# Optimization experiments

Hardware: AMD Instinct MI355X
Metric: run time of the kernel (lower is better)

## Reference

```python
import jax, jax.numpy as jnp
from jax import lax
import numpy as np

D_MODEL = 1024
BATCH = 4
SEQ = 8192
DEPTH = 4
DEC_BATCH = 32
DEC_SEQ = 16
PAST_LEN = 2048

CHUNK = 64
Q_BLOCK = 128
SB_BLOCK = 128
A_HEADS = 4
A_NOPE = 64
A_ROPE = 32
A_V = 128
A_KV_RANK = 256
ROPE_THETA = 10000.0
B_HEADS = 4
B_HEAD_DIM = 64
FORGET_BIAS_INIT = 2.0
C_HEADS = 4
C_HEAD_DIM = 64

A_WIDTH = A_HEADS * A_V
B_WIDTH = B_HEADS * B_HEAD_DIM
C_WIDTH = C_HEADS * C_HEAD_DIM
D_MIX = A_WIDTH + B_WIDTH + C_WIDTH
A_SCALE = (A_NOPE + A_ROPE) ** -0.5
B_SCALE = B_HEAD_DIM ** -0.5
C_SCALE = C_HEAD_DIM ** -0.5
IN_SIZES = (A_HEADS * A_NOPE, A_HEADS * A_ROPE, A_KV_RANK, A_ROPE,
            B_WIDTH, B_WIDTH, B_WIDTH, B_HEADS,
            C_WIDTH, C_WIDTH, C_WIDTH, D_MIX)
IN_COLS = int(sum(IN_SIZES))
IN_SPLITS = tuple(int(v) for v in np.cumsum(IN_SIZES)[:-1])
GROUP_SPLITS = (A_WIDTH, A_WIDTH + B_WIDTH)
NORM_EPS = 1e-6
NEG_INF = -1e30


def rmsnorm(x, g):
    xf = x.astype(jnp.float32)
    y = xf * lax.rsqrt(jnp.mean(xf * xf, axis=-1, keepdims=True) + NORM_EPS)
    return (y * g.astype(jnp.float32)).astype(x.dtype)


def rope(x, pos):
    half = x.shape[-1] // 2
    inv = ROPE_THETA ** (-jnp.arange(half, dtype=jnp.float32) / half)
    ang = pos.astype(jnp.float32)[:, None] * inv[None, :]
    ang = ang.reshape((ang.shape[0],) + (1,) * (x.ndim - 3) + (half,))
    cos, sin = jnp.cos(ang), jnp.sin(ang)
    xf = x.astype(jnp.float32)
    x1, x2 = xf[..., :half], xf[..., half:]
    return jnp.concatenate([x1 * cos - x2 * sin, x1 * sin + x2 * cos], axis=-1).astype(x.dtype)


def exclusive_suffix_sum(lk):
    L = lk.shape[-1]
    nk = -(-L // SB_BLOCK)
    pad = nk * SB_BLOCK - L
    lkp = jnp.pad(lk, ((0, 0), (0, 0), (0, 0), (0, pad))).reshape(lk.shape[:3] + (nk, SB_BLOCK))
    idx = jnp.arange(SB_BLOCK)
    tri = (idx[:, None] > idx[None, :]).astype(lk.dtype)
    within = jnp.einsum('bhqnj,js->bhqns', lkp, tri)
    bidx = jnp.arange(nk)
    btri = (bidx[:, None] > bidx[None, :]).astype(lk.dtype)
    later = jnp.einsum('bhqm,mn->bhqn', jnp.sum(lkp, axis=-1), btri)
    return (within + later[..., None]).reshape(lk.shape[:3] + (nk * SB_BLOCK,))[..., :L]


def project(h, pos, w_in, kv_norm, forget_bias):
    B, T, _ = h.shape
    (a_qn, a_qr, a_ckv, a_kr, b_q, b_k, b_v, b_f,
     c_q, c_k, c_v, gate) = jnp.split(h @ w_in, IN_SPLITS, axis=-1)
    a_qn = a_qn.reshape(B, T, A_HEADS, A_NOPE)
    a_qr = rope(a_qr.reshape(B, T, A_HEADS, A_ROPE), pos)
    a_ckv = rmsnorm(a_ckv, kv_norm)
    a_kr = rope(a_kr, pos)
    b_q = b_q.reshape(B, T, B_HEADS, B_HEAD_DIM)
    b_k = b_k.reshape(B, T, B_HEADS, B_HEAD_DIM)
    b_v = b_v.reshape(B, T, B_HEADS, B_HEAD_DIM)
    b_logf = jax.nn.log_sigmoid(b_f.astype(jnp.float32) + forget_bias.astype(jnp.float32))
    c_q = c_q.reshape(B, T, C_HEADS, C_HEAD_DIM)
    c_k = c_k.reshape(B, T, C_HEADS, C_HEAD_DIM)
    c_v = c_v.reshape(B, T, C_HEADS, C_HEAD_DIM)
    return (a_qn, a_qr, a_ckv, a_kr, b_q, b_k, b_v, b_logf, c_q, c_k, c_v, gate)


def attend_block(queries, keys, q_pos, k_pos):
    a_qn, a_qr, b_q, b_Fq, c_q = queries
    a_k, a_kr, a_v, b_k, b_v, b_Fk, c_k, c_v = keys
    B, Tq = a_qn.shape[0], a_qn.shape[1]
    s = (jnp.einsum('bqhd,bkhd->bhqk', a_qn, a_k)
         + jnp.einsum('bqhr,bkr->bhqk', a_qr, a_kr)).astype(jnp.float32)
    chunk_ok = (k_pos[None, :] // CHUNK) <= (q_pos[:, None] // CHUNK)
    p = jax.nn.softmax(jnp.where(chunk_ok, s, NEG_INF), axis=-1)
    o_a = jnp.einsum('bhqk,bkhd->bqhd', p.astype(a_v.dtype), a_v)
    causal = k_pos[None, :] <= q_pos[:, None]
    decay = jnp.transpose(b_Fq, (0, 2, 1))[:, :, :, None] - jnp.transpose(b_Fk, (0, 2, 1))[:, :, None, :]
    s = jnp.einsum('bqhd,bkhd->bhqk', b_q, b_k).astype(jnp.float32) + decay
    p = jax.nn.softmax(jnp.where(causal, s, NEG_INF), axis=-1)
    o_b = jnp.einsum('bhqk,bkhd->bqhd', p.astype(b_v.dtype), b_v)
    strict = k_pos[None, :] < q_pos[:, None]
    z = jnp.einsum('bqhd,bkhd->bhqk', c_q, c_k).astype(jnp.float32)
    log_keep = jnp.where(strict, jax.nn.log_sigmoid(-z), 0.0)
    log_after = exclusive_suffix_sum(log_keep)
    w = jnp.exp(jnp.where(strict, z + log_keep + log_after, NEG_INF))
    o_c = jnp.einsum('bhqk,bkhd->bqhd', w.astype(c_v.dtype), c_v)
    return jnp.concatenate([o_a.reshape(B, Tq, A_WIDTH), o_b.reshape(B, Tq, B_WIDTH),
                            o_c.reshape(B, Tq, C_WIDTH)], axis=-1)


def merge_groups(o, gate, out_norm, w_out):
    oa, ob, oc = jnp.split(o, GROUP_SPLITS, axis=-1)
    ga, gb, gc = jnp.split(out_norm, GROUP_SPLITS, axis=-1)
    normed = jnp.concatenate([rmsnorm(oa, ga), rmsnorm(ob, gb), rmsnorm(oc, gc)], axis=-1)
    return (normed * jax.nn.silu(gate)) @ w_out


def layer(x, pos, past, norm_pre, norm_post, w_in, kv_norm, w_uk, w_uv, forget_bias, out_norm, w_out):
    B, T, _ = x.shape
    h = rmsnorm(x, norm_pre)
    (a_qn, a_qr, a_ckv, a_kr, b_q, b_k, b_v, b_logf,
     c_q, c_k, c_v, gate) = project(h, pos, w_in, kv_norm, forget_bias)
    rows = (a_ckv, a_kr, b_k, b_v, b_logf, c_k, c_v)
    if past is None:
        full = rows
        k_pos = pos
    else:
        full = tuple(jnp.concatenate([pc.astype(r.dtype), r], axis=1) for pc, r in zip(past, rows))
        k_pos = jnp.arange(full[0].shape[1], dtype=jnp.int32)
    f_ckv, f_kr, f_bk, f_bv, f_logf, f_ck, f_cv = full
    a_k = jnp.einsum('bkr,rhd->bkhd', f_ckv, w_uk)
    a_v = jnp.einsum('bkr,rhd->bkhd', f_ckv, w_uv)
    F = lax.cumsum(f_logf.astype(jnp.float32), axis=1)
    Fq = F[:, F.shape[1] - T:]
    keys = (a_k, f_kr, a_v, f_bk, f_bv, F, f_ck, f_cv)
    queries = (a_qn * A_SCALE, a_qr * A_SCALE, b_q * B_SCALE, Fq, c_q * C_SCALE)
    if past is None:
        outs = []
        for i in range(T // Q_BLOCK):
            q0, q1 = i * Q_BLOCK, (i + 1) * Q_BLOCK
            outs.append(attend_block(tuple(t[:, q0:q1] for t in queries),
                                     tuple(t[:, :q1] for t in keys), pos[q0:q1], k_pos[:q1]))
        o = jnp.concatenate(outs, axis=1)
    else:
        o = attend_block(queries, keys, pos, k_pos)
    y = merge_groups(o, gate, out_norm, w_out)
    return x + rmsnorm(y, norm_post), rows


def setup_inputs(seed: int = 0) -> dict:
    key = jax.random.key(seed)
    ks = jax.random.split(key, 20)
    f32 = jnp.float32
    nrm = lambda k, shape, scale=1.0: scale * jax.random.normal(k, shape, f32)
    return {
        'x_prompt': nrm(ks[0], (BATCH, SEQ, D_MODEL)),
        'x_sample': nrm(ks[1], (DEC_BATCH, DEC_SEQ, D_MODEL)),
        'cache_mla_ckv': nrm(ks[2], (DEPTH, DEC_BATCH, PAST_LEN, A_KV_RANK)),
        'cache_mla_kpe': nrm(ks[3], (DEPTH, DEC_BATCH, PAST_LEN, A_ROPE)),
        'cache_fox_k': nrm(ks[4], (DEPTH, DEC_BATCH, PAST_LEN, B_HEADS, B_HEAD_DIM)),
        'cache_fox_v': nrm(ks[5], (DEPTH, DEC_BATCH, PAST_LEN, B_HEADS, B_HEAD_DIM)),
        'cache_fox_logf': jax.nn.log_sigmoid(FORGET_BIAS_INIT + nrm(ks[6], (DEPTH, DEC_BATCH, PAST_LEN, B_HEADS))),
        'cache_sb_k': nrm(ks[7], (DEPTH, DEC_BATCH, PAST_LEN, C_HEADS, C_HEAD_DIM)),
        'cache_sb_v': nrm(ks[8], (DEPTH, DEC_BATCH, PAST_LEN, C_HEADS, C_HEAD_DIM)),
        'norm_pre': 1.0 + nrm(ks[9], (DEPTH, D_MODEL), 0.05),
        'norm_post': 1.0 + nrm(ks[10], (DEPTH, D_MODEL), 0.05),
        'w_in': nrm(ks[11], (DEPTH, D_MODEL, IN_COLS), D_MODEL ** -0.5),
        'mla_kv_norm': 1.0 + nrm(ks[12], (DEPTH, A_KV_RANK), 0.05),
        'mla_w_uk': nrm(ks[13], (DEPTH, A_KV_RANK, A_HEADS, A_NOPE), A_KV_RANK ** -0.5),
        'mla_w_uv': nrm(ks[14], (DEPTH, A_KV_RANK, A_HEADS, A_V), A_KV_RANK ** -0.5),
        'fox_forget_bias': FORGET_BIAS_INIT + nrm(ks[15], (DEPTH, B_HEADS), 0.1),
        'out_norm': 1.0 + nrm(ks[16], (DEPTH, D_MIX), 0.05),
        'w_out': nrm(ks[17], (DEPTH, D_MIX, D_MODEL), D_MIX ** -0.5),
    }


def reference(x_prompt, x_sample, cache_mla_ckv, cache_mla_kpe, cache_fox_k, cache_fox_v,
              cache_fox_logf, cache_sb_k, cache_sb_v, norm_pre, norm_post, w_in, mla_kv_norm,
              mla_w_uk, mla_w_uv, fox_forget_bias, out_norm, w_out):
    past_len = cache_mla_ckv.shape[2]
    pos_p = jnp.arange(x_prompt.shape[1], dtype=jnp.int32)
    pos_s = past_len + jnp.arange(x_sample.shape[1], dtype=jnp.int32)
    xp, xs = x_prompt, x_sample
    rows_p, rows_s = [], []
    for l in range(DEPTH):
        wl = (norm_pre[l], norm_post[l], w_in[l], mla_kv_norm[l], mla_w_uk[l], mla_w_uv[l],
              fox_forget_bias[l], out_norm[l], w_out[l])
        xp, rp = layer(xp, pos_p, None, *wl)
        past = (cache_mla_ckv[l], cache_mla_kpe[l], cache_fox_k[l], cache_fox_v[l],
                cache_fox_logf[l], cache_sb_k[l], cache_sb_v[l])
        xs, rs = layer(xs, pos_s, past, *wl)
        rows_p.append(rp)
        rows_s.append(rs)
    st = lambda rows, i: jnp.stack([r[i] for r in rows], axis=0)
    return (xp, xs,
            st(rows_p, 0), st(rows_p, 1), st(rows_p, 2), st(rows_p, 3), st(rows_p, 4), st(rows_p, 5), st(rows_p, 6),
            st(rows_s, 0), st(rows_s, 1), st(rows_s, 2), st(rows_s, 3), st(rows_s, 4), st(rows_s, 5), st(rows_s, 6))
```

## Files before the change

kernel.hip:

```cpp
#include <hip/hip_runtime.h>
#include <cstdio>
#include <cstdint>
namespace pg8 {
#define PG8_LAS __attribute__((address_space(3)))
typedef unsigned short bf16_t;
typedef short bf16x8 __attribute__((ext_vector_type(8)));
typedef float f32x4 __attribute__((ext_vector_type(4)));
typedef unsigned u32x4 __attribute__((ext_vector_type(4)));
constexpr int BM = 256, BK = 64, HALF = 128, HTB = HALF * BK * 2  , STAGE_BYTES = 8 * HTB, NXCD = 8, WGM = 8;

__host__ __device__ __forceinline__ int lds_byte(int r, int c) { const int st = (r >> 4) * 2 + (c >> 5), rr = r & 15, cc = c & 31, ob = rr * 64 + cc * 2; return st * 1024 + (ob ^ (((ob >> 9) & 1) << 5)); }
__host__ __device__ __forceinline__ void stage_rc(int b, int& R, int& C) { const int st = b / 1024, sb = b % 1024, swz = sb ^ (((sb >> 9) & 1) << 5); R = (st >> 1) * 16 + swz / 64; C = (st & 1) * 32 + (swz % 64) / 2; }
__host__ __device__ __forceinline__ int perm32(int rho) { const int n = rho >> 4, i = rho & 15; return 8 * (i >> 2) + 4 * n + (i & 3); }

struct Unit { int pm, pn; };
struct Gemm { const bf16_t* A; const bf16_t* Bt; int M, N, K; };

struct StaticOrder {
    int nM, nN, nwg, G, c;
    __host__ __device__ void init(int M, int N, int G_, int c_) { nM = M / BM; nN = N / BM; nwg = nM * nN; G = G_; c = c_; }
    __host__ __device__ bool next(int i, Unit& u) const {
        const long L = (long)i * G + c; if (L >= nwg) return false;
        int wgid = (int)L; { const int q = nwg / NXCD, r = nwg % NXCD, xcd = wgid % NXCD, off = wgid / NXCD; wgid = (xcd < r ? xcd * (q + 1) : r * (q + 1) + (xcd - r) * q) + off; }
        const int nig = WGM * nN, gid = wgid / nig, fm = gid * WGM, gsz = (nM - fm) < WGM ? (nM - fm) : WGM;
        u.pm = fm + ((wgid % nig) % gsz); u.pn = (wgid % nig) / gsz; return true;
    }
    __device__ __forceinline__ void a_ready(const Unit&) const {}
    __device__ __forceinline__ void done(const Unit&) const {}
};

__device__ __forceinline__ unsigned cvt_pk_bf16(float lo, float hi) { unsigned r; asm volatile("v_cvt_pk_bf16_f32 %0, %1, %2" : "=v"(r) : "v"(lo), "v"(hi)); return r; }
typedef float f32x2 __attribute__((ext_vector_type(2)));
template <class Epi, class Sched, bool ALIGN_EPI = false, bool SP2 = false>
__device__ __forceinline__ void gemm_phase(PG8_LAS unsigned char* lds, const Gemm g, const Sched& S, const Epi& E) {
    int tid_ = threadIdx.x; asm volatile("" : "+v"(tid_));
    const int tid = tid_, wid = __builtin_amdgcn_readfirstlane(tid >> 6), lane = tid & 63, wr = wid >> 2, wc = wid & 3, fr = lane & 15, fq = lane >> 4;
    const int K = g.K, nt = K / BK;
    unsigned voffA[2], voffB[2];
#pragma unroll
    for (int i = 0; i < 2; ++i) { int R, C; stage_rc(tid * 16 + i * 8192, R, C); const int Rb = Epi::PERM ? ((R & ~31) + perm32(R & 31)) : R;
        voffA[i] = (unsigned)(R * K + C) * 2u; voffB[i] = (unsigned)(Rb * K + C) * 2u; }
    const size_t kstep = (size_t)(BK * 2);
    const size_t hstep = (size_t)HALF * K * 2;
    const size_t tstep = 2 * hstep;
    const unsigned ldsw = (unsigned)wid * 1024u;
    const int aoff = lds_byte(wr * 64 + fr, fq * 8), boff = lds_byte(wc * 32 + fr, fq * 8);
#define PG8_SA(b, h) (((b) * 2 + (h)) * HTB)
#define PG8_SB(b, h) ((4 + (b) * 2 + (h)) * HTB)
#define PG8_STAGE(bufoff, gbase, voff) do { _Pragma("unroll") for (int _i = 0; _i < 2; ++_i) \
        __builtin_amdgcn_global_load_lds((const unsigned*)((const char*)(gbase) + (voff)[_i]), (PG8_LAS unsigned*)(lds + (bufoff) + ldsw + _i * 8192), 16, 0, 0); } while (0)
#define PG8_LDA(dst, b, h) do { _Pragma("unroll") for (int m = 0; m < 4; ++m) _Pragma("unroll") for (int k = 0; k < 2; ++k) dst[m][k] = *(const PG8_LAS bf16x8*)(lds + PG8_SA(b, h) + aoff + m * 2048 + k * 1024); } while (0)
#define PG8_LDB(dst, b, h) do { _Pragma("unroll") for (int n = 0; n < 2; ++n) _Pragma("unroll") for (int k = 0; k < 2; ++k) dst[n][k] = *(const PG8_LAS bf16x8*)(lds + PG8_SB(b, h) + boff + n * 2048 + k * 1024); } while (0)
#define PG8_MMA(ai, bj, At, Bt) do { __builtin_amdgcn_s_setprio(1); _Pragma("unroll") for (int m = 0; m < 4; ++m) _Pragma("unroll") for (int n = 0; n < 2; ++n) _Pragma("unroll") for (int k = 0; k < 2; ++k) \
        acc[ai][bj][m][n] = __builtin_amdgcn_mfma_f32_16x16x32_bf16(Bt[n][k], At[m][k], acc[ai][bj][m][n], 0, 0, 0); __builtin_amdgcn_s_setprio(0); } while (0)
#define PG8_WAIT_V(n) asm volatile("s_waitcnt vmcnt(" #n ")" ::: "memory")
#define PG8_WAIT_L(n) asm volatile("s_waitcnt lgkmcnt(" #n ")" ::: "memory")
#define PG8_BAR __builtin_amdgcn_s_barrier()
#define PG8_SCHED __builtin_amdgcn_sched_barrier(0)
    Unit cur, nxt; int ui = 0;
    if (!S.next(0, cur)) return;
    f32x4 acc[2][2][4][2];
#pragma unroll
    for (int a = 0; a < 2; ++a)
#pragma unroll
        for (int b = 0; b < 2; ++b)
#pragma unroll
            for (int m = 0; m < 4; ++m)
#pragma unroll
                for (int n = 0; n < 2; ++n) acc[a][b][m][n] = (f32x4){0.f, 0.f, 0.f, 0.f};
    bf16x8 At[4][2], B0[2][2], B1[2][2];
    const char* cA = (const char*)g.A + (size_t)cur.pm * tstep; const char* cB = (const char*)g.Bt + (size_t)cur.pn * tstep;
    S.a_ready(cur);
    if constexpr (Epi::MID) E.prep(cur, 0, tid);
    if constexpr (SP2) {
        PG8_STAGE(PG8_SB(0, 0), cB, voffB); PG8_STAGE(PG8_SB(0, 1), cB + hstep, voffB); PG8_STAGE(PG8_SA(0, 0), cA, voffA); PG8_STAGE(PG8_SA(0, 1), cA + hstep, voffA);
        if (wr == 1) PG8_BAR;
        PG8_WAIT_V(2); PG8_BAR;
        PG8_STAGE(PG8_SB(1, 0), cB + kstep, voffB); PG8_STAGE(PG8_SA(1, 0), cA + kstep, voffA); PG8_STAGE(PG8_SB(1, 1), cB + hstep + kstep, voffB);
        PG8_WAIT_V(6); PG8_BAR;
    } else {
        PG8_STAGE(PG8_SB(0, 0), cB, voffB); PG8_STAGE(PG8_SA(0, 0), cA, voffA); PG8_STAGE(PG8_SB(0, 1), cB + hstep, voffB); PG8_STAGE(PG8_SA(0, 1), cA + hstep, voffA);
        if (wr == 1) PG8_BAR;
        PG8_WAIT_V(4); PG8_BAR;
        PG8_STAGE(PG8_SB(1, 0), cB + kstep, voffB); PG8_STAGE(PG8_SA(1, 0), cA + kstep, voffA); PG8_STAGE(PG8_SB(1, 1), cB + hstep + kstep, voffB);
        PG8_WAIT_V(6); PG8_BAR;
    }
    for (;;) {
        const bool has_next = S.next(ui + 1, nxt);
        const char* nA = has_next ? (const char*)g.A + (size_t)nxt.pm * tstep : cA; const char* nB = has_next ? (const char*)g.Bt + (size_t)nxt.pn * tstep : cB;
        for (int t = 0; t < nt; t += 2) {
            if constexpr (Epi::MID) { if (t == Epi::MID_T0 || t == Epi::MID_T1) E.mid(acc, ui & 1, t == Epi::MID_T0 ? 0 : 1, wr, fr); }
            const bool last = (t == nt - 2);
            const char* a1 = cA + (size_t)(t + 1) * kstep;
            const char* a2 = last ? nA : cA + (size_t)(t + 2) * kstep; const char* b2 = last ? nB : cB + (size_t)(t + 2) * kstep;
            const char* a3 = a2 + kstep; const char* b3 = b2 + kstep;
            if (last && has_next) S.a_ready(nxt);
            if constexpr (SP2) {
            PG8_LDB(B0, 0, 0); PG8_LDB(B1, 0, 1); PG8_SCHED; PG8_LDA(At, 0, 0); PG8_STAGE(PG8_SA(1, 1), a1 + hstep, voffA);
            PG8_WAIT_V(8); PG8_WAIT_L(0); PG8_BAR; PG8_MMA(0, 0, At, B0); PG8_MMA(0, 1, At, B1); PG8_BAR; PG8_SCHED;
            PG8_LDA(At, 0, 1); PG8_STAGE(PG8_SB(0, 0), b2, voffB); PG8_STAGE(PG8_SB(0, 1), b2 + hstep, voffB); PG8_STAGE(PG8_SA(0, 0), a2, voffA);
            PG8_WAIT_V(8); PG8_WAIT_L(0); PG8_BAR; PG8_MMA(1, 0, At, B0); PG8_MMA(1, 1, At, B1); PG8_BAR; PG8_SCHED;
            PG8_LDB(B0, 1, 0); PG8_LDB(B1, 1, 1); PG8_SCHED; PG8_LDA(At, 1, 0); PG8_STAGE(PG8_SA(0, 1), a2 + hstep, voffA);
            PG8_WAIT_V(8); PG8_WAIT_L(0); PG8_BAR; PG8_MMA(0, 0, At, B0); PG8_MMA(0, 1, At, B1); PG8_BAR; PG8_SCHED;
            PG8_LDA(At, 1, 1); PG8_STAGE(PG8_SB(1, 0), b3, voffB); PG8_STAGE(PG8_SB(1, 1), b3 + hstep, voffB); PG8_STAGE(PG8_SA(1, 0), a3, voffA);
            PG8_WAIT_V(8); PG8_WAIT_L(0); PG8_BAR; PG8_MMA(1, 0, At, B0); PG8_MMA(1, 1, At, B1); PG8_BAR; PG8_SCHED;
            } else {
            PG8_LDB(B0, 0, 0); PG8_SCHED; PG8_LDA(At, 0, 0); PG8_STAGE(PG8_SA(1, 1), a1 + hstep, voffA);
            PG8_WAIT_L(8); PG8_BAR; PG8_WAIT_L(0); PG8_MMA(0, 0, At, B0); PG8_BAR; PG8_SCHED;
            PG8_LDB(B1, 0, 1); PG8_STAGE(PG8_SB(0, 0), b2, voffB);
            PG8_BAR; PG8_WAIT_L(0); PG8_MMA(0, 1, At, B1); PG8_BAR;
            PG8_LDA(At, 0, 1); PG8_STAGE(PG8_SA(0, 0), a2, voffA);
            PG8_BAR; PG8_WAIT_L(0); PG8_MMA(1, 0, At, B0); PG8_BAR; PG8_SCHED;
            PG8_STAGE(PG8_SB(0, 1), b2 + hstep, voffB);
// ... 62 lines not shown
    volatile LAS unsigned* st;
};

__device__ __forceinline__ XcdBarrier xcd_barrier_post(unsigned* bar, volatile LAS unsigned* st) {
    XcdBarrier b; b.bar = bar; b.x = xb_xcc_id(); b.st = st;
    if (threadIdx.x == 0) (void)xb_add(&bar[XB_XCNT(b.x)], 1u);
    return b;
}
__device__ __forceinline__ void xcd_barrier_complete(unsigned* bar, unsigned x, unsigned& nloc, unsigned& nx) {
    const unsigned G = gridDim.x * gridDim.y * gridDim.z;
    unsigned sum, cnt, mine, sp = 0u;
    for (;;) {
        sum = 0u; cnt = 0u; mine = 0u;
#pragma unroll
        for (unsigned j = 0; j < 16; ++j) { const unsigned c = xb_ld(&bar[XB_XCNT(j)]); sum += c; cnt += (c > 0u) ? 1u : 0u; mine = (j == x) ? c : mine; }
        if (sum == G) break;
        __builtin_amdgcn_s_sleep(1);
        if ((++sp & 255u) == 0u) { if (xb_ld(&bar[XB_TMO])) break; if (sp > XB_SPIN_CAP) { atomicAdd(&bar[XB_TMO], 1u); break; } }
    }
    nloc = mine > 0u ? mine : 1u; nx = cnt > 0u ? cnt : 1u;
}

__device__ __forceinline__ void xcd_barrier(const XcdBarrier& b) {
    asm volatile("s_waitcnt vmcnt(0)" ::: "memory");
    __syncthreads();
    if (threadIdx.x == 0) {
        unsigned* bar = b.bar;
        __builtin_amdgcn_s_waitcnt(0);
        unsigned nloc = b.st[0], nx = b.st[1];
        if (nloc == 0u) { xcd_barrier_complete(bar, b.x, nloc, nx); b.st[0] = nloc; b.st[1] = nx; }
        const unsigned old = xb_add(&bar[XB_XSUB(b.x)], 1u);
        const unsigned gen = old / nloc;
        if (old + 1u == (gen + 1u) * nloc) {
            __builtin_amdgcn_fence(__ATOMIC_RELEASE, "agent");
            asm volatile("s_waitcnt vmcnt(0)" ::: "memory");
            const unsigned og = xb_add(&bar[XB_TOP], 1u);
            const unsigned tg = og / nx;
            if (og + 1u == (tg + 1u) * nx) xb_add(&bar[XB_TOPGEN], 1u);
            else XB_SPIN(xb_ld(&bar[XB_TOPGEN]) == tg, bar);
            __builtin_amdgcn_fence(__ATOMIC_ACQUIRE, "agent");
            xb_add(&bar[XB_XGEN(b.x)], 1u);
            asm volatile("s_waitcnt vmcnt(0)" ::: "memory");
        } else {
            XB_SPIN(xb_ld(&bar[XB_XGEN(b.x)]) == gen, bar);
            __builtin_amdgcn_fence(__ATOMIC_ACQUIRE, "agent");
            asm volatile("s_waitcnt vmcnt(0)" ::: "memory");
        }
    }
    __syncthreads();
}

constexpr int D = 1024, NL = 4;
constexpr int PB = 4, PT = 8192, MP = PB * PT;
constexpr int SBN = 32, STN = 16, PAST = 2048, MS = SBN * STN;
constexpr int M = MP + MS;
constexpr int SKEYS = PAST + STN;
constexpr int SPITCH = 2112;
constexpr int KROWS = MP + SBN * SPITCH;
constexpr int M3 = M + SBN * PAST;
constexpr int NIN = 3236, NINP = 3328;
constexpr float EPS = 1e-6f;
constexpr float LOG2E = 1.4426950408889634f;
constexpr float EXIT_LOG2 = -40.0f;
constexpr float QA_SC = 0.10206207261596575f * LOG2E, QB_SC = 0.125f * LOG2E, QC_SC = 0.125f * LOG2E;

constexpr size_t O_YP = 0, O_YS = O_YP + (size_t)MP * D, O_PCKV = O_YS + (size_t)MS * D, O_PKPE = O_PCKV + (size_t)NL * MP * 256, O_PFK = O_PKPE + (size_t)NL * MP * 32,
                 O_PFV = O_PFK + (size_t)NL * MP * 256, O_PLF = O_PFV + (size_t)NL * MP * 256, O_PSK = O_PLF + (size_t)NL * MP * 4, O_PSV = O_PSK + (size_t)NL * MP * 256,
                 O_SCKV = O_PSV + (size_t)NL * MP * 256, O_SKPE = O_SCKV + (size_t)NL * MS * 256, O_SFK = O_SKPE + (size_t)NL * MS * 32, O_SFV = O_SFK + (size_t)NL * MS * 256,
                 O_SLF = O_SFV + (size_t)NL * MS * 256, O_SSK = O_SLF + (size_t)NL * MS * 4, O_SSV = O_SSK + (size_t)NL * MS * 256, O_END = O_SSV + (size_t)NL * MS * 256;
static_assert(O_END == 209264640ull, "output size");

constexpr size_t MiB = 1u << 20;
constexpr size_t WS_CTL = 0, CTL_ZERO_BYTES = 1 * MiB;
constexpr size_t WS_ROPE = 1 * MiB, WS_WIN = 2 * MiB, WS_WUKV = 28 * MiB, WS_WOUT = 30 * MiB, WS_XN = 38 * MiB, WS_QA = 103 * MiB, WS_QB = 128 * MiB, WS_QC = 145 * MiB,
                 WS_GATE = 162 * MiB, WS_OP = 227 * MiB, WS_Y = 292 * MiB, WS_CKVB = 357 * MiB, WS_KA = 406 * MiB, WS_KR = 455 * MiB, WS_VA = 462 * MiB, WS_KB = 560 * MiB,
                 WS_VB = 609 * MiB, WS_KC = 658 * MiB, WS_VC = 707 * MiB, WS_LOGF = 756 * MiB, WS_FB = 758 * MiB, WS_SS = 760 * MiB, WS_KR2 = 762 * MiB, WS_RSTD = 769 * MiB, WS_END = 770 * MiB;
static_assert(WS_WIN + (size_t)NL * NINP * D * 2 <= WS_WUKV && WS_WUKV + (size_t)NL * 768 * 256 * 2 <= WS_WOUT && WS_WOUT + (size_t)NL * D * D * 2 <= WS_XN, "ws map 1");
static_assert(WS_XN + (size_t)M * D * 2 <= WS_QA && WS_QA + (size_t)(M + 64) * 384 * 2 <= WS_QB && WS_QB + (size_t)(M + 64) * 256 * 2 <= WS_QC && WS_QC + (size_t)(M + 64) * 256 * 2 <= WS_GATE, "ws map 2");
static_assert(WS_GATE + (size_t)M * D * 2 <= WS_OP && WS_OP + (size_t)M * D * 2 <= WS_Y && WS_Y + (size_t)M * D * 2 <= WS_CKVB && WS_CKVB + (size_t)M3 * 256 * 2 <= WS_KA, "ws map 3");
static_assert(WS_KA + (size_t)KROWS * 256 * 2 <= WS_KR && WS_KR + (size_t)KROWS * 32 * 2 <= WS_VA && WS_VA + (size_t)KROWS * 512 * 2 <= WS_KB && WS_KB + (size_t)KROWS * 256 * 2 <= WS_VB, "ws map 4");
static_assert(WS_VB + (size_t)KROWS * 256 * 2 <= WS_KC && WS_KC + (size_t)KROWS * 256 * 2 <= WS_VC && WS_VC + (size_t)KROWS * 256 * 2 <= WS_LOGF && WS_LOGF + (size_t)KROWS * 16 <= WS_FB && WS_FB + (size_t)KROWS * 16 <= WS_SS && WS_SS + (size_t)M * 48 <= WS_END, "ws map 5");
constexpr int CW_QUEUE = 64;
constexpr int CW_XQ = 1024;
constexpr int CW_KMAX = 512;
constexpr int CW_BAR = 4096;
constexpr int RING_BYTES = 131072, MISC_OFF = RING_BYTES, PTR_OFF = RING_BYTES + 256, SCR_OFF = RING_BYTES + 512, LDS_BYTES = 147456;

typedef unsigned short bf16_t;
typedef short bf16x8 __attribute__((ext_vector_type(8)));
typedef short s16x4 __attribute__((ext_vector_type(4)));
typedef float f32x4 __attribute__((ext_vector_type(4)));
typedef float f32x16 __attribute__((ext_vector_type(16)));
typedef unsigned u32x4 __attribute__((ext_vector_type(4)));
typedef unsigned u32x2 __attribute__((ext_vector_type(2)));
typedef float f32x2_t __attribute__((ext_vector_type(2)));
typedef __bf16 bf16x2_t __attribute__((ext_vector_type(2)));
__device__ __forceinline__ unsigned cvtpk(float lo, float hi) { f32x2_t v = {lo, hi}; bf16x2_t b = __builtin_convertvector(v, bf16x2_t); return __builtin_bit_cast(unsigned, b); }
__device__ __forceinline__ float bf_lo(unsigned w) { return __uint_as_float(w << 16); }
__device__ __forceinline__ float bf_hi(unsigned w) { return __uint_as_float(w & 0xffff0000u); }
__device__ __forceinline__ float wave_sum(float v) {
#pragma unroll
    for (int o = 1; o < 64; o <<= 1) v += __shfl_xor(v, o);
    return v;
}
__device__ __forceinline__ float half_swap_sum(float v) { auto rr = __builtin_amdgcn_permlane32_swap(__float_as_uint(v), __float_as_uint(v), false, false); return __uint_as_float(rr[0]) + __uint_as_float(rr[1]); }
__device__ __forceinline__ float half_swap_max(float v) { auto rr = __builtin_amdgcn_permlane32_swap(__float_as_uint(v), __float_as_uint(v), false, false); return fmaxf(__uint_as_float(rr[0]), __uint_as_float(rr[1])); }
__device__ __forceinline__ int fresh_tid() { int t = threadIdx.x; asm volatile("" : "+v"(t)); return t; }
__device__ __forceinline__ size_t kr_off(int l) { return (l & 1) ? WS_KR2 : WS_KR; }
__device__ __forceinline__ int krow_of(int m) { return m < MP ? m : MP + ((m - MP) >> 4) * SPITCH + PAST + ((m - MP) & 15); }
__device__ __forceinline__ int pos_of(int m) { return m < MP ? (m & (PT - 1)) : PAST + ((m - MP) & 15); }
__device__ __forceinline__ float* rows_out(float* out, size_t off_p, size_t off_s, int l, int m, int W) {
    return m < MP ? out + off_p + ((size_t)l * MP + m) * W : out + off_s + ((size_t)l * MS + (m - MP)) * W;
}

struct Params { const float* in[18]; float* out; unsigned char* ws; int ph_lo, ph_hi; };
__device__ __forceinline__ const float* inp(LAS unsigned char* lds, int i) {
    const unsigned long long v = ((const LAS unsigned long long*)(lds + PTR_OFF))[i];
    const unsigned lo = __builtin_amdgcn_readfirstlane((unsigned)v), hi = __builtin_amdgcn_readfirstlane((unsigned)(v >> 32));
    return (const float*)(const GAS float*)(((unsigned long long)hi << 32) | lo);
}
#define WSP(T, off) ((T*)(ws + (off)))

__device__ __forceinline__ int win_logical_col(int n) {
    const int tile = n >> 8, c = n & 255;
    switch (tile) {
        case 0: return c;
        case 1: { const int blk = c >> 5, p = c & 31, e = 16 * ((p >> 2) & 1) + 4 * (p >> 3) + (p & 3);
                  if (blk < 4) return 256 + 32 * blk + e; if (blk == 4) return 640 + e; if (blk == 5 && p < 4) return 1440 + p; return -1; }
        case 2: return 384 + c;
        case 3: return 672 + c;
        case 4: return 928 + c;
        case 5: return 1184 + c;
        case 6: return 1444 + c;
        case 7: return 1700 + c;
        case 8: return 1956 + c;
        default: return 2212 + 256 * (tile - 9) + c;
    }
}
__device__ __forceinline__ void p0_item(unsigned char* ws, LAS unsigned char* lds, int kind, int l, int item, LAS float* scr, int lane) {
    const int K = kind == 1 ? 256 : 1024, N = kind == 0 ? NINP : kind == 1 ? 768 : 1024;
    const int nblk = N / 32, kb = item / nblk, nb = item % nblk, k0 = 64 * kb, n0 = 32 * nb;
    const int n = n0 + (lane & 31);
    const float* src; int ld; int col;
    if (kind == 0) { src = inp(lds, 11) + (size_t)l * D * NIN; ld = NIN; col = win_logical_col(n); }
    else if (kind == 1) { if (n < 256) { src = inp(lds, 13) + (size_t)l * 256 * 256; ld = 256; col = n; } else { src = inp(lds, 14) + (size_t)l * 256 * 512; ld = 512; col = n - 256; } }
    else { src = inp(lds, 17) + (size_t)l * D * D; ld = D; col = n; }
    const float* gain = kind == 0 ? inp(lds, 9) + l * D : kind == 2 ? inp(lds, 16) + l * D : nullptr;
#pragma unroll 8
    for (int i = 0; i < 32; ++i) { const int kk = 2 * i + (lane >> 5); float v = 0.f;
        if (col >= 0) { v = src[(size_t)(k0 + kk) * ld + col]; if (gain) v *= gain[k0 + kk]; }
        scr[kk * 33 + (lane & 31)] = v; }
    asm volatile("s_waitcnt lgkmcnt(0)" ::: "memory");
    bf16_t* WT = (bf16_t*)(ws + (kind == 0 ? WS_WIN + (size_t)l * NINP * D * 2 : kind == 1 ? WS_WUKV + (size_t)l * 768 * 256 * 2 : WS_WOUT + (size_t)l * D * D * 2));
    const int c = lane & 7;
#pragma unroll
    for (int j = 0; j < 4; ++j) { const int nn = (lane >> 3) + 8 * j; const LAS float* s = scr + (8 * c) * 33 + nn;
        u32x4 o; o.x = cvtpk(s[0 * 33], s[1 * 33]); o.y = cvtpk(s[2 * 33], s[3 * 33]); o.z = cvtpk(s[4 * 33], s[5 * 33]); o.w = cvtpk(s[6 * 33], s[7 * 33]);
        *(u32x4*)(WT + (size_t)(n0 + nn) * K + k0 + 8 * c) = o; }
    asm volatile("s_waitcnt lgkmcnt(0)" ::: "memory");
}
__device__ __forceinline__ void p0_prologue(unsigned char* ws, LAS unsigned char* lds) {
    const int tid = fresh_tid(), lane = tid & 63, wid = __builtin_amdgcn_readfirstlane(tid >> 6);
    LAS float* scr = (LAS float*)(lds + wid * 16384);
    const int gw = blockIdx.x * 8 + wid, NGW = gridDim.x * 8;
    constexpr int I0 = 16 * (NINP / 32), I1 = 4 * 24, I2 = 16 * 32, IL = I0 + I1 + I2;
    for (int it = gw; it < IL; it += NGW) {
// ... 770 lines not shown
        const int kb0 = 32 * (t) + 8 * hh;                                          \
        const bool need_mask = ((t) == NT - 1); \
        if (TYPE != 2) { \
            if (TYPE == 1) {     \
                _Pragma("unroll") for (int i = 0; i < 16; ++i) { const float f = __shfl(i < 8 ? fk0 : fk1, (lane & 32) | (i & 7)); s0[i] -= f; } } \
            if (need_mask) { \
                _Pragma("unroll") for (int i = 0; i < 16; ++i) { const int k0 = kb0 + 16 * (i >> 3) + (i & 7); const bool ok = TYPE == 0 ? (k0 < SKEYS) : (k0 <= qpos); s0[i] = ok ? s0[i] : -INFINITY; } } \
            float rm = s0[0]; \
            _Pragma("unroll") for (int i = 1; i < 16; ++i) rm = fmaxf(rm, s0[i]); \
            rm = half_swap_max(rm); \
            const bool first = ((t) == NT - 1); \
            if (first || __any(rm > 8.0f)) { \
                const float dl = first ? rm : fmaxf(rm, 0.f); \
                mrun += dl; \
                _Pragma("unroll") for (int i = 0; i < 16; ++i) s0[i] -= dl; \
                const float cin = (TYPE == 1 ? fq : 0.f) - mrun; \
                _Pragma("unroll") for (int i = 0; i < 16; ++i) negc[i] = cin; \
                if (!first) { const float f = __builtin_amdgcn_exp2f(-dl); lrun *= f; \
                    _Pragma("unroll") for (int d = 0; d < NDB; ++d) _Pragma("unroll") for (int i = 0; i < 16; ++i) o[d][i] *= f; } \
            } \
            float ls = 0.f; \
            _Pragma("unroll") for (int i = 0; i < 16; ++i) { s0[i] = __builtin_amdgcn_exp2f(s0[i]); ls += s0[i]; } \
            lrun += ls; \
        } else { \
            f32x16 lk0; \
            _Pragma("unroll") for (int i = 0; i < 16; ++i) { const float z0 = s0[i]; const float sp0 = fmaxf(z0, 0.f) + __builtin_amdgcn_logf(1.0f + __builtin_amdgcn_exp2f(-fabsf(z0))); lk0[i] = -sp0; s0[i] = z0 - sp0; } \
            if (need_mask) { \
                _Pragma("unroll") for (int i = 0; i < 16; ++i) { const int k0 = kb0 + 16 * (i >> 3) + (i & 7); const bool ok = k0 < qpos; lk0[i] = ok ? lk0[i] : 0.f; s0[i] = ok ? s0[i] : -INFINITY; } } \
            f32x16 sf0; float gt[2]; \
            _Pragma("unroll") for (int a = 0; a < 2; ++a) { float r0 = 0.f; \
                _Pragma("unroll") for (int e = 7; e >= 0; --e) { sf0[8 * a + e] = r0; r0 += lk0[8 * a + e]; } \
                gt[a] = r0; } \
            float pt[2], gs[2]; \
            _Pragma("unroll") for (int c = 0; c < 2; ++c) pt[c] = __shfl_xor(gt[c], 32); \
            float later = 0.f; \
            _Pragma("unroll") for (int c = 1; c >= 0; --c) { gs[c] = later + (hh == 0 ? pt[c] : 0.f); later += gt[c] + pt[c]; } \
            _Pragma("unroll") for (int i = 0; i < 16; ++i) s0[i] = __builtin_amdgcn_exp2f(s0[i] + sf0[i] + gs[i >> 3] + carry); \
            carry += later; \
        } \
        bf16x8 pk[2]; pk[0] = pack8(s0, 0); pk[1] = pack8(s0, 8); \
        {     \
            s16x4 vl[NDB][2], vh[NDB][2]; \
            _Pragma("unroll") for (int d = 0; d < NDB; ++d) _Pragma("unroll") for (int ks = 0; ks < 2; ++ks) { vl[d][ks] = tr_rd(Vl + vrd + (16 * ks) * VP + 64 * d); vh[d][ks] = tr_rd(Vl + vrd + (16 * ks + 4) * VP + 64 * d); } \
             \
            _Pragma("unroll") for (int d = 0; d < NDB; ++d) _Pragma("unroll") for (int ks = 0; ks < 2; ++ks) { const bf16x8 vf = __builtin_shufflevector(vl[d][ks], vh[d][ks], 0, 1, 2, 3, 4, 5, 6, 7); o[d] = MFMA32(vf, pk[ks], o[d]); } \
             \
        } \
        if (TYPE == 2) done = __all(carry < EXIT_LOG2);        \
    } while (0)
    if (PD == 1) {
        SO_LOAD(NT - 1, 0);
        for (int t = NT - 1; t >= 0; --t) { SO_BODY(t, 0); if (TYPE == 2 && done) break; }
    } else {
        SO_LOAD(NT - 1, 0); SO_LOAD(NT - 2, PD - 1);
        for (int t = NT - 1; t >= 0; t -= 2) {
            SO_BODY(t, 0); if (done) break;
            if (t >= 1) { SO_BODY(t - 1, PD - 1); if (done) break; }
        }
    }
#undef SO_BODY
#undef SO_LOAD
#undef F2B
    {
        float inv = 1.0f;
        if (TYPE != 2) { const float lt = half_swap_sum(lrun); inv = 1.0f / lt; }
        float ssq = 0.f;
#pragma unroll
        for (int d = 0; d < NDB; ++d)
#pragma unroll
            for (int i = 0; i < 16; ++i) { o[d][i] *= inv; ssq += o[d][i] * o[d][i]; }
        ssq = half_swap_sum(ssq);
        if (r32 < STN) {
            if (hh == 0) WSP(float, WS_SS)[(size_t)qrow * 12 + TYPE * 4 + h] = ssq;
            const int col0 = (TYPE == 0 ? 0 : TYPE == 1 ? 512 : 768) + h * DV + 4 * hh;
#pragma unroll
            for (int d = 0; d < NDB; ++d) { u32x2 gw[4];
#pragma unroll
                for (int g = 0; g < 4; ++g) gw[g] = *(const u32x2*)(WSP(const bf16_t, WS_GATE) + (size_t)qrow * D + col0 + 32 * d + 8 * g);
#pragma unroll
                for (int g = 0; g < 4; ++g) { u32x2 w; w.x = cvtpk(o[d][4 * g] * bf_lo(gw[g].x), o[d][4 * g + 1] * bf_hi(gw[g].x)); w.y = cvtpk(o[d][4 * g + 2] * bf_lo(gw[g].y), o[d][4 * g + 3] * bf_hi(gw[g].y));
                    *(u32x2*)(WSP(bf16_t, WS_OP) + (size_t)qrow * D + col0 + 32 * d + 8 * g) = w; } }
        }
    }
    __syncthreads();
}
constexpr int CV_CHUNKS = 4096, N_CV_CKV = SBN * PAST * 256 / 8 / CV_CHUNKS, N_CV_KPE = SBN * PAST * 32 / 8 / CV_CHUNKS, N_CV = N_CV_CKV + N_CV_KPE;
constexpr int P0_I0 = 16 * (NINP / 32), P0_I1 = 4 * 24, P0_I2 = 16 * 32, P0_IL = P0_I0 + P0_I1 + P0_I2, N_WT = P0_IL / 8;
static_assert(P0_IL % 8 == 0, "weight items per layer in units of 8");
__device__ __forceinline__ void conv_unit(unsigned char* ws, LAS unsigned char* lds, int ln, int u) {
    const int tid = fresh_tid();
    const bool ckv = u < N_CV_CKV; const int v = ckv ? u : u - N_CV_CKV;
    const float* src = ckv ? inp(lds, 2) + (size_t)ln * SBN * PAST * 256 : inp(lds, 3) + (size_t)ln * SBN * PAST * 32;
    f32x4 a[8], b[8];
#pragma unroll
    for (int k = 0; k < 8; ++k) { const size_t q = (size_t)v * CV_CHUNKS + tid + 512 * k; a[k] = *(const f32x4*)(src + q * 8); b[k] = *(const f32x4*)(src + q * 8 + 4); }
#pragma unroll
    for (int k = 0; k < 8; ++k) { const int q = v * CV_CHUNKS + tid + 512 * k;
        bf16_t* dst; if (ckv) dst = WSP(bf16_t, WS_CKVB) + (size_t)M * 256 + (size_t)q * 8; else { const int per_b = PAST * 32 / 8, sb = q / per_b, rem = q % per_b; dst = (bf16_t*)(ws + kr_off(ln)) + (size_t)MP * 32 + (size_t)sb * SPITCH * 32 + (size_t)rem * 8; }
        u32x4 o; o.x = cvtpk(a[k][0], a[k][1]); o.y = cvtpk(a[k][2], a[k][3]); o.z = cvtpk(b[k][0], b[k][1]); o.w = cvtpk(b[k][2], b[k][3]); *(u32x4*)dst = o; }
}
__device__ __forceinline__ void weight_unit(unsigned char* ws, LAS unsigned char* lds, int ln, int u) {
    const int tid = fresh_tid(), lane = tid & 63, wid = __builtin_amdgcn_readfirstlane(tid >> 6);
    LAS float* scr = (LAS float*)(lds + wid * 16384);
    int r = u * 8 + wid;
    if (r < P0_I0) p0_item(ws, lds, 0, ln, r, scr, lane);
    else if (r < P0_I0 + P0_I1) p0_item(ws, lds, 1, ln, r - P0_I0, scr, lane);
    else p0_item(ws, lds, 2, ln, r - P0_I0 - P0_I1, scr, lane);
}
constexpr int NU_P = 32 * 16, NU_S = SBN * 4 / 8, NU_T = NU_P + NU_S, NU_ALL = 3 * NU_T;
__device__ __forceinline__ int q_fetch(unsigned* head, LAS int* slot) {
    __syncthreads();
    if (threadIdx.x == 0) *slot = (int)__hip_atomic_fetch_add(head, 1u, __ATOMIC_RELAXED, __HIP_MEMORY_SCOPE_AGENT);
    __syncthreads();
    return __builtin_amdgcn_readfirstlane(*slot);
}
template <int TYPE>
__device__ __forceinline__ void attn_prompt(unsigned char* ws, LAS unsigned char* lds, int l, int xq, int v) {
    const int qb = 31 - (v >> 1), bh = 2 * xq + (v & 1), b = bh >> 2, h = bh & 3;
#ifndef PP_MASK
#define PP_MASK 7
#endif
    if ((PP_MASK >> TYPE) & 1) attn_pp<TYPE>(ws, lds, l, b * PT + qb * 256, b * PT, qb * 256, h);
    else attn_unit<TYPE, false>(ws, lds, l, b * PT + qb * 256, 256, b * PT, qb * 256, PT, h);
}
template <int TYPE>
__device__ __forceinline__ void prompt_queues(unsigned char* ws, LAS unsigned char* lds, int l, LAS int* slot) {
    const int x = (int)(xb_xcc_id() & 7u);
    unsigned* const hb = (unsigned*)(ws + WS_CTL) + CW_XQ + ((l * 3 + TYPE) * 8) * 16;
    int xq = x;
    int v = q_fetch(hb + xq * 16, slot);
    for (;;) {
        while (v < 64) { attn_prompt<TYPE>(ws, lds, l, xq, v); v = q_fetch(hb + xq * 16, slot); }
        __syncthreads();
        if (threadIdx.x == 0) { unsigned h[8];
#pragma unroll
            for (int i = 0; i < 8; ++i) h[i] = __hip_atomic_fetch_add(hb + ((x + i) & 7) * 16, 0u, __ATOMIC_RELAXED, __HIP_MEMORY_SCOPE_AGENT);
            int pick = -1;
#pragma unroll
            for (int i = 7; i >= 0; --i) pick = h[i] < 64u ? ((x + i) & 7) : pick;
            *slot = pick; }
        __syncthreads(); xq = __builtin_amdgcn_readfirstlane(*slot);
        if (xq < 0) break;
        v = q_fetch(hb + xq * 16, slot);
    }
}
__device__ __forceinline__ void p4_attention(unsigned char* ws, float* out, int l, LAS unsigned char* lds, int rep) {
    unsigned* head = (unsigned*)(ws + WS_CTL) + CW_QUEUE + 64 * l + 16 * rep; LAS int* slot = (LAS int*)(lds + MISC_OFF + 64);
#define NEXT_BEGIN() int nx_ = 0; if (threadIdx.x == 0) nx_ = (int)__hip_atomic_fetch_add(head, 1u, __ATOMIC_RELAXED, __HIP_MEMORY_SCOPE_AGENT)
#define NEXT_END() do { if (threadIdx.x == 0) *slot = nx_; __syncthreads(); u = __builtin_amdgcn_readfirstlane(*slot); } while (0)
    const int ncv = (l + 1 < NL) ? N_CV : 0, nwt = (l + 1 < NL) ? N_WT : 0;
    const int b0 = ncv, b1 = b0 + nwt, b2 = b1 + NU_S, b3 = b2 + NU_S, b4 = b3 + NU_S;
    int u = q_fetch(head, slot);
    while (u < b0) { NEXT_BEGIN(); conv_unit(ws, lds, l + 1, u); NEXT_END(); }
    while (u < b1) { NEXT_BEGIN(); weight_unit(ws, lds, l + 1, u - b0); NEXT_END(); }
    while (u < b2) { NEXT_BEGIN(); sample_octet<0>(ws, out, lds, l, u - b1); NEXT_END(); }
    while (u < b3) { NEXT_BEGIN(); sample_octet<1>(ws, out, lds, l, u - b2); NEXT_END(); }
    while (u < b4) { NEXT_BEGIN(); sample_octet<2>(ws, out, lds, l, u - b3); NEXT_END(); }
    prompt_queues<0>(ws, lds, l, slot);
    prompt_queues<1>(ws, lds, l, slot);
    prompt_queues<2>(ws, lds, l, slot);
#undef NEXT_BEGIN
#undef NEXT_END
}
constexpr int N_PHASES = 2 + 5 * NL;
__global__ void __launch_bounds__(512, 2) fwd(Params P) {
    extern __shared__ __attribute__((aligned(16))) unsigned char lds_raw[];
    LAS unsigned char* lds = (LAS unsigned char*)lds_raw;
    const int tid = threadIdx.x;
    if (tid < 64) ((LAS unsigned*)(lds + MISC_OFF))[tid] = 0u;
    if (tid < 18) ((LAS unsigned long long*)(lds + PTR_OFF))[tid] = (unsigned long long)P.in[tid];
    __syncthreads();
    unsigned char* const ws0 = P.ws; float* const out0 = P.out;
    unsigned* ctl = (unsigned*)(ws0 + WS_CTL);
    XcdBarrier bar = xcd_barrier_post(ctl + CW_BAR, (volatile LAS unsigned*)(lds + MISC_OFF + 32));
    const int lo = P.ph_lo, hi = P.ph_hi;
#ifndef PHM
#define PHM 0x7f
#endif
#ifndef REP_P1
#define REP_P1 1
#endif
#ifndef REP_P2
#define REP_P2 1
#endif
#ifndef REP_P3
#define REP_P3 1
#endif
#ifndef REP_P4
#define REP_P4 1
#endif
#ifndef REP_P5
#define REP_P5 1
#endif
#define IN(k) (lo <= (k) && (k) < hi)
#define SEAM(k) do { if (IN(k) && IN((k) + 1)) { XcdBarrier b2_ = bar; unsigned* bb_ = b2_.bar; asm volatile("" : "+s"(bb_)); b2_.bar = bb_; xcd_barrier(b2_); } } while (0)
#define FRESH() unsigned long long ws_i_ = (unsigned long long)ws0, out_i_ = (unsigned long long)out0; asm volatile("" : "+s"(ws_i_), "+s"(out_i_)); unsigned char* ws = (unsigned char*)(GAS unsigned char*)ws_i_; float* out = (float*)(GAS float*)out_i_; (void)out
    if ((PHM & 1) && IN(0)) { FRESH(); p0_prologue(ws, lds); }
    SEAM(0);
    for (int l = 0; l <= NL; ++l) {
        const int pb = 1 + 5 * l;
        if ((PHM & 2) && IN(pb)) { FRESH(); p1_norm(ws, out, lds, l); }
        if (l == NL) break;
        SEAM(pb);
        if ((PHM & 4) && IN(pb + 1)) { FRESH();
            pg8::Gemm g{(const pg8::bf16_t*)(ws + WS_XN), (const pg8::bf16_t*)(ws + WS_WIN + (size_t)l * NINP * D * 2), M, NINP, D};
            pg8::StaticOrder S; S.init(M, NINP, (int)gridDim.x, (int)blockIdx.x);
            EpiP2 E; E.ws = ws; E.out = out; E.kvnorm = inp(lds, 12) + l * 256; E.fbias = inp(lds, 15) + l * 4; E.l = l; E.scr = (LAS float*)(lds + SCR_OFF);
            _Pragma("nounroll") for (int rep = 0; rep < REP_P2; ++rep) pg8::gemm_phase<EpiP2, pg8::StaticOrder, true, true>(lds, g, S, E);
        }
        SEAM(pb + 1);
        if ((PHM & 8) && IN(pb + 2)) { FRESH();
            if (blockIdx.x < 36) cumsum_task(ws, l, (int)blockIdx.x, lds);
            int k3 = 256; asm volatile("" : "+s"(k3));
            pg8::Gemm g{(const pg8::bf16_t*)(ws + WS_CKVB), (const pg8::bf16_t*)(ws + WS_WUKV + (size_t)l * 768 * 256 * 2), M3, 768, k3};
            pg8::StaticOrder S; S.init(M3, 768, (int)gridDim.x, (int)blockIdx.x);
            EpiP3 E; E.ws = ws;
            _Pragma("nounroll") for (int rep = 0; rep < REP_P3; ++rep) pg8::gemm_phase<EpiP3, pg8::StaticOrder, true, true>(lds, g, S, E);
        }
        SEAM(pb + 2);
        if ((PHM & 16) && IN(pb + 3)) { FRESH(); _Pragma("nounroll") for (int rep = 0; rep < REP_P4; ++rep) p4_attention(ws, out, l, lds, rep); }
        SEAM(pb + 3);
        if ((PHM & 64) && IN(pb + 4)) { FRESH();
            pg8::Gemm g{(const pg8::bf16_t*)(ws + WS_OP), (const pg8::bf16_t*)(ws + WS_WOUT + (size_t)l * D * D * 2), M, D, D};
            pg8::StaticOrder S; S.init(M, D, (int)gridDim.x, (int)blockIdx.x);
            EpiP5 E; E.ws = ws; E.tab = (LAS float*)(lds + SCR_OFF);
            _Pragma("nounroll") for (int rep = 0; rep < REP_P5; ++rep) pg8::gemm_phase<EpiP5, pg8::StaticOrder, true, true>(lds, g, S, E);
        }
        SEAM(pb + 4);
    }
#undef IN
#undef SEAM
}

#ifndef MK_SPLIT
#define MK_SPLIT 0
#endif
extern "C" void kernel_launch(void* const* d_in, const int* in_sizes, int n_in, void* d_out, int out_size, void* d_ws, size_t ws_size, hipStream_t stream) {
    static int grid = 0;
    if (grid == 0) {
        if (n_in != 18 || (size_t)out_size != O_END || ws_size < WS_END) { fprintf(stderr, "kernel_launch: unexpected shapes: n_in %d out %d ws %zu\n", n_in, out_size, ws_size); grid = -1; return; }
        int dev = 0, cus = 0, per_cu = 0;
        if (hipGetDevice(&dev) != hipSuccess || hipDeviceGetAttribute(&cus, hipDeviceAttributeMultiprocessorCount, dev) != hipSuccess) { grid = -1; return; }
        if (hipFuncSetAttribute((const void*)fwd, hipFuncAttributeMaxDynamicSharedMemorySize, LDS_BYTES) != hipSuccess) { fprintf(stderr, "kernel_launch: hipFuncSetAttribute failed\n"); grid = -1; return; }
        if (hipOccupancyMaxActiveBlocksPerMultiprocessor(&per_cu, (const void*)fwd, 512, LDS_BYTES) != hipSuccess || per_cu < 1) { fprintf(stderr, "kernel_launch: occupancy query reports %d blocks per CU\n", per_cu); (void)hipGetLastError(); grid = -1; return; }
        grid = cus;
    }
    if (grid < 0) return;
    (void)hipMemsetAsync((char*)d_ws + WS_CTL, 0, CTL_ZERO_BYTES, stream);
    Params p{};
    for (int i = 0; i < 18; ++i) p.in[i] = (const float*)d_in[i];
    p.out = (float*)d_out; p.ws = (unsigned char*)d_ws;
#if MK_SPLIT
    for (int ph = 0; ph < N_PHASES; ++ph) { p.ph_lo = ph; p.ph_hi = ph + 1; hipLaunchKernelGGL(fwd, dim3(grid), dim3(512), LDS_BYTES, stream, p); }
#else
    p.ph_lo = 0; p.ph_hi = N_PHASES;
    hipLaunchKernelGGL(fwd, dim3(grid), dim3(512), LDS_BYTES, stream, p);
#endif
    const hipError_t le = hipPeekAtLastError();
    if (le != hipSuccess) fprintf(stderr, "kernel_launch: launch failed: %s\n", hipGetErrorName(le));
}
```

Baseline: 3.791 ms.

## Overlap sample-row output projection with prompt attention queues

Each sample-attention block now signals completion through a per-layer counter. Blocks then claim the eight sample-row output-projection tiles from a queue, spin-waiting until all sample units are done. These tiles are computed inside the attention phase, between prompt queues, so the later output-projection phase only covers prompt rows. The grid barrier after the prologue is also dropped, which removes a sync but assumes the norm phase does not depend on prologue results. The spin-wait and the extra atomics add latency and a risk of ordering problems.

```diff
diff --git a/kernel.hip b/kernel.hip
--- a/kernel.hip
+++ b/kernel.hip
@@ -29,6 +29,12 @@
     __device__ __forceinline__ void done(const Unit&) const {}
 };
 
+struct OneUnit {
+    int pm, pn;
+    __host__ __device__ bool next(int i, Unit& u) const { if (i > 0) return false; u.pm = pm; u.pn = pn; return true; }
+    __device__ __forceinline__ void a_ready(const Unit&) const {}
+    __device__ __forceinline__ void done(const Unit&) const {}
+};
 __device__ __forceinline__ unsigned cvt_pk_bf16(float lo, float hi) { unsigned r; asm volatile("v_cvt_pk_bf16_f32 %0, %1, %2" : "=v"(r) : "v"(lo), "v"(hi)); return r; }
 typedef float f32x2 __attribute__((ext_vector_type(2)));
 template <class Epi, class Sched, bool ALIGN_EPI = false, bool SP2 = false>
@@ -257,6 +263,7 @@
 static_assert(WS_VB + (size_t)KROWS * 256 * 2 <= WS_KC && WS_KC + (size_t)KROWS * 256 * 2 <= WS_VC && WS_VC + (size_t)KROWS * 256 * 2 <= WS_LOGF && WS_LOGF + (size_t)KROWS * 16 <= WS_FB && WS_FB + (size_t)KROWS * 16 <= WS_SS && WS_SS + (size_t)M * 48 <= WS_END, "ws map 5");
 constexpr int CW_QUEUE = 64;
 constexpr int CW_XQ = 1024;
+constexpr int CW_SDONE = 768;
 constexpr int CW_KMAX = 512;
 constexpr int CW_BAR = 4096;
 constexpr int RING_BYTES = 131072, MISC_OFF = RING_BYTES, PTR_OFF = RING_BYTES + 256, SCR_OFF = RING_BYTES + 512, LDS_BYTES = 147456;
@@ -1193,7 +1200,10 @@
                     *(u32x2*)(WSP(bf16_t, WS_OP) + (size_t)qrow * D + col0 + 32 * d + 8 * g) = w; } }
         }
     }
+    asm volatile("s_waitcnt vmcnt(0)" ::: "memory");
     __syncthreads();
+    if (tid == 0) { __builtin_amdgcn_fence(__ATOMIC_RELEASE, "agent"); asm volatile("s_waitcnt vmcnt(0)" ::: "memory");
+        __hip_atomic_fetch_add(WSP(unsigned, WS_CTL) + CW_SDONE + 16 * l, 1u, __ATOMIC_RELAXED, __HIP_MEMORY_SCOPE_AGENT); }
 }
 constexpr int CV_CHUNKS = 4096, N_CV_CKV = SBN * PAST * 256 / 8 / CV_CHUNKS, N_CV_KPE = SBN * PAST * 32 / 8 / CV_CHUNKS, N_CV = N_CV_CKV + N_CV_KPE;
 constexpr int P0_I0 = 16 * (NINP / 32), P0_I1 = 4 * 24, P0_I2 = 16 * 32, P0_IL = P0_I0 + P0_I1 + P0_I2, N_WT = P0_IL / 8;
@@ -1253,6 +1263,21 @@
         __syncthreads(); xq = __builtin_amdgcn_readfirstlane(*slot);
         if (xq < 0) break;
         v = q_fetch(hb + xq * 16, slot);
+    }
+}
+__device__ __forceinline__ void sample_outproj(unsigned char* ws, LAS unsigned char* lds, int l, LAS int* slot) {
+    unsigned* const ctl = WSP(unsigned, WS_CTL) + CW_SDONE + 16 * l;
+    int u = q_fetch(ctl + 8, slot);
+    while (u < 8) {
+        if (threadIdx.x == 0) { unsigned sp = 0;
+            while (__hip_atomic_fetch_add(ctl, 0u, __ATOMIC_RELAXED, __HIP_MEMORY_SCOPE_AGENT) < 3u * NU_S) { __builtin_amdgcn_s_sleep(8); if (++sp > (1u << 18)) break; }
+            __builtin_amdgcn_fence(__ATOMIC_ACQUIRE, "agent"); asm volatile("s_waitcnt vmcnt(0)" ::: "memory"); }
+        __syncthreads();
+        pg8::Gemm g{(const pg8::bf16_t*)(ws + WS_OP), (const pg8::bf16_t*)(ws + WS_WOUT + (size_t)l * D * D * 2), M, D, D};
+        pg8::OneUnit S; S.pm = MP / 256 + (u >> 2); S.pn = u & 3;
+        EpiP5 E; E.ws = ws; E.tab = (LAS float*)(lds + SCR_OFF);
+        pg8::gemm_phase<EpiP5, pg8::OneUnit, true, true>(lds, g, S, E);
+        u = q_fetch(ctl + 8, slot);
     }
 }
 __device__ __forceinline__ void p4_attention(unsigned char* ws, float* out, int l, LAS unsigned char* lds, int rep) {
@@ -1268,6 +1293,7 @@
     while (u < b3) { NEXT_BEGIN(); sample_octet<1>(ws, out, lds, l, u - b2); NEXT_END(); }
     while (u < b4) { NEXT_BEGIN(); sample_octet<2>(ws, out, lds, l, u - b3); NEXT_END(); }
     prompt_queues<0>(ws, lds, l, slot);
+    sample_outproj(ws, lds, l, slot);
     prompt_queues<1>(ws, lds, l, slot);
     prompt_queues<2>(ws, lds, l, slot);
 #undef NEXT_BEGIN
@@ -1307,7 +1333,7 @@
 #define SEAM(k) do { if (IN(k) && IN((k) + 1)) { XcdBarrier b2_ = bar; unsigned* bb_ = b2_.bar; asm volatile("" : "+s"(bb_)); b2_.bar = bb_; xcd_barrier(b2_); } } while (0)
 #define FRESH() unsigned long long ws_i_ = (unsigned long long)ws0, out_i_ = (unsigned long long)out0; asm volatile("" : "+s"(ws_i_), "+s"(out_i_)); unsigned char* ws = (unsigned char*)(GAS unsigned char*)ws_i_; float* out = (float*)(GAS float*)out_i_; (void)out
     if ((PHM & 1) && IN(0)) { FRESH(); p0_prologue(ws, lds); }
-    SEAM(0);
+    if (!(IN(0) && IN(1))) SEAM(0);
     for (int l = 0; l <= NL; ++l) {
         const int pb = 1 + 5 * l;
         if ((PHM & 2) && IN(pb)) { FRESH(); p1_norm(ws, out, lds, l); }
@@ -1333,7 +1359,7 @@
         SEAM(pb + 3);
         if ((PHM & 64) && IN(pb + 4)) { FRESH();
             pg8::Gemm g{(const pg8::bf16_t*)(ws + WS_OP), (const pg8::bf16_t*)(ws + WS_WOUT + (size_t)l * D * D * 2), M, D, D};
-            pg8::StaticOrder S; S.init(M, D, (int)gridDim.x, (int)blockIdx.x);
+            pg8::StaticOrder S; S.init(MP, D, (int)gridDim.x, (int)blockIdx.x);
             EpiP5 E; E.ws = ws; E.tab = (LAS float*)(lds + SCR_OFF);
             _Pragma("nounroll") for (int rep = 0; rep < REP_P5; ++rep) pg8::gemm_phase<EpiP5, pg8::StaticOrder, true, true>(lds, g, S, E);
         }
```

New measurement: 3.710 ms. 2.1% less time.
